# Performance work log

Hardware: AMD Instinct MI355X
Metric: run time of the kernel (lower is better)

Reference implementation:

```python
"""Hybrid decoder trunk: DEPTH post-norm (DeepNorm) layers, each a single mixer sub-layer with
parallel head groups: forgetting attention (FoX), chunkwise retention (RetNet) and stick-breaking
attention, all reading the same residual-stream input through one combined input projection,
each branch gated by SiLU(gate), concatenated over head groups into one output projection.

Inputs:
  x           (BATCH, SEQ, D_MODEL)
  w_in        (DEPTH, D_MODEL, 4*D_MIX + N_FOX_HEADS)   columns: [q | k | v | gate | forget-gate logits]
  b_fgate     (DEPTH, N_FOX_HEADS)
  ret_gn_gain (DEPTH, D_RET)
  w_out       (DEPTH, D_MIX, D_MODEL)
  ln_gain     (DEPTH, D_MODEL)
  ln_bias     (DEPTH, D_MODEL)
Output: (BATCH, SEQ, D_MODEL)
"""
import jax, jax.numpy as jnp
from jax import lax

D_MODEL = 1024
BATCH = 16
SEQ = 2048
DEPTH = 2

HEAD_DIM = 64
N_FOX_HEADS = 6
N_RET_HEADS = 6
N_SB_HEADS = 4
N_HEADS = N_FOX_HEADS + N_RET_HEADS + N_SB_HEADS
D_MIX = N_HEADS * HEAD_DIM
D_RET = N_RET_HEADS * HEAD_DIM
Q_BLOCK = 128
RET_CHUNK = 128
ROPE_BASE = 10000.0
LN_EPS = 1e-5
GN_EPS = 1e-5
DEEPNORM_ALPHA = (2 * DEPTH) ** 0.25
DEEPNORM_BETA = (8 * DEPTH) ** -0.25
FGATE_BIAS_MEAN = 3.0


def _layernorm(x, gain, bias):
    xf = x.astype(jnp.float32)
    mu = jnp.mean(xf, axis=-1, keepdims=True)
    var = jnp.mean(jnp.square(xf - mu), axis=-1, keepdims=True)
    return ((xf - mu) * lax.rsqrt(var + LN_EPS) * gain + bias).astype(x.dtype)


def _rotary(t, pos):
    half = t.shape[-1] // 2
    inv_freq = 1.0 / (ROPE_BASE ** (jnp.arange(half, dtype=jnp.float32) / half))
    ang = pos[:, None] * inv_freq[None, :]
    cos, sin = jnp.cos(ang), jnp.sin(ang)
    t1, t2 = t[..., :half], t[..., half:]
    return jnp.concatenate([t1 * cos - t2 * sin, t1 * sin + t2 * cos], axis=-1)


def _to_blocks(t, n_blocks, block):
    B, H = t.shape[0], t.shape[1]
    t = t.reshape((B, H, n_blocks, block) + t.shape[3:])
    return jnp.moveaxis(t, 2, 0)


def _from_blocks(o):
    nb, B, H, blk, d = o.shape
    return o.transpose(1, 0, 3, 2, 4).reshape(B, nb * blk, H * d)


def _fox_attention(q, k, v, c):
    B, H, S, d = q.shape
    nb = S // Q_BLOCK
    scale = d ** -0.5
    k_pos = jnp.arange(S)

    def block(args):
        qi, ci, i = args
        q_pos = i * Q_BLOCK + jnp.arange(Q_BLOCK)
        s = jnp.einsum('bhqd,bhkd->bhqk', qi, k).astype(jnp.float32) * scale
        s = s + ci[..., None] - c[:, :, None, :]
        s = jnp.where(k_pos[None, :] <= q_pos[:, None], s, -jnp.inf)
        p = jax.nn.softmax(s, axis=-1)
        return jnp.einsum('bhqk,bhkd->bhqd', p.astype(v.dtype), v)

    o = lax.map(block, (_to_blocks(q, nb, Q_BLOCK), _to_blocks(c, nb, Q_BLOCK), jnp.arange(nb)))
    return _from_blocks(o)


def _stick_breaking(q, k, v):
    B, H, S, d = q.shape
    nb = S // Q_BLOCK
    scale = d ** -0.5
    k_pos = jnp.arange(S)

    def block(args):
        qi, i = args
        q_pos = i * Q_BLOCK + jnp.arange(Q_BLOCK)
        z = jnp.einsum('bhqd,bhkd->bhqk', qi, k).astype(jnp.float32) * scale
        strict = k_pos[None, :] < q_pos[:, None]
        log_rem = jnp.where(strict, jax.nn.log_sigmoid(-z), 0.0)
        tail = lax.cumsum(log_rem, axis=3, reverse=True) - log_rem
        log_a = jax.nn.log_sigmoid(z) + tail
        a = jnp.where(strict, jnp.exp(log_a), 0.0)
        return jnp.einsum('bhqk,bhkd->bhqd', a.astype(v.dtype), v)

    o = lax.map(block, (_to_blocks(q, nb, Q_BLOCK), jnp.arange(nb)))
    return _from_blocks(o)


def _retention(q, k, v, gn_gain):
    B, H, S, d = q.shape
    C = RET_CHUNK
    nc = S // C
    pos = jnp.arange(S, dtype=jnp.float32)
    q = _rotary(q, pos)
    k = _rotary(k, pos) * (d ** -0.5)
    log_g = jnp.log(1.0 - 2.0 ** (-5.0 - jnp.arange(H, dtype=jnp.float32)))
    idx = jnp.arange(C, dtype=jnp.float32)
    diff = idx[:, None] - idx[None, :]
    intra_decay = jnp.where(diff >= 0, jnp.exp(jnp.maximum(diff, 0.0)[None] * log_g[:, None, None]), 0.0)
    query_decay = jnp.exp((idx[None, :] + 1.0) * log_g[:, None])
    key_decay = jnp.exp((C - 1.0 - idx[None, :]) * log_g[:, None])
    chunk_decay = jnp.exp(C * log_g)

    def step(state, inp):
        qc, kc, vc = inp
        scores = jnp.einsum('bhnd,bhmd->bhnm', qc, kc) * intra_decay
        o = jnp.einsum('bhnm,bhmv->bhnv', scores, vc)
        o = o + jnp.einsum('bhnd,bhdv->bhnv', qc, state) * query_decay[:, :, None]
        new_state = chunk_decay[:, None, None] * state + jnp.einsum(
            'bhmd,bhmv->bhdv', kc * key_decay[:, :, None], vc)
        return new_state, o

    state0 = jnp.zeros((B, H, d, d), jnp.float32)
    _, o = lax.scan(step, state0, (_to_blocks(q, nc, C), _to_blocks(k, nc, C), _to_blocks(v, nc, C)))
    o = o.transpose(1, 0, 3, 2, 4)
    o = o.reshape(B, S, H, d)
    mu = jnp.mean(o, axis=-1, keepdims=True)
    var = jnp.mean(jnp.square(o - mu), axis=-1, keepdims=True)
    o = (o - mu) * lax.rsqrt(var + GN_EPS) * gn_gain.astype(jnp.float32).reshape(H, d)
    return o.reshape(B, S, H * d)


def _hybrid_layer(x, w_in, b_fgate, gn_gain, w_out, ln_gain, ln_bias):
    B, S, _ = x.shape
    proj = jnp.einsum('bsd,de->bse', x, w_in)
    q = proj[..., :D_MIX]
    k = proj[..., D_MIX:2 * D_MIX]
    v = proj[..., 2 * D_MIX:3 * D_MIX]
    gate = proj[..., 3 * D_MIX:4 * D_MIX]
    f_logit = (proj[..., 4 * D_MIX:] + b_fgate).astype(jnp.float32)

    def heads(t):
        return t.reshape(B, S, N_HEADS, HEAD_DIM).transpose(0, 2, 1, 3)

    q, k, v = heads(q), heads(k), heads(v)
    f0, f1 = 0, N_FOX_HEADS
    r0, r1 = N_FOX_HEADS, N_FOX_HEADS + N_RET_HEADS

    c = lax.cumsum(jax.nn.log_sigmoid(f_logit), axis=1).transpose(0, 2, 1)
    o_fox = _fox_attention(q[:, f0:f1], k[:, f0:f1], v[:, f0:f1], c)
    o_ret = _retention(q[:, r0:r1].astype(jnp.float32), k[:, r0:r1].astype(jnp.float32),
                       v[:, r0:r1].astype(jnp.float32), gn_gain).astype(x.dtype)
    o_sb = _stick_breaking(q[:, r1:], k[:, r1:], v[:, r1:])

    y = jnp.concatenate([o_fox.astype(x.dtype), o_ret, o_sb.astype(x.dtype)], axis=-1) * jax.nn.silu(gate)
    out = jnp.einsum('bse,ed->bsd', y, w_out)
    return _layernorm(DEEPNORM_ALPHA * x + out, ln_gain, ln_bias)


def setup_inputs(seed: int = 0) -> dict:
    key = jax.random.key(seed)
    ks = jax.random.split(key, 10)
    std_in = D_MODEL ** -0.5
    x = jax.random.normal(ks[0], (BATCH, SEQ, D_MODEL), jnp.float32)
    w_qk = jax.random.normal(ks[1], (DEPTH, D_MODEL, 2 * D_MIX), jnp.float32) * std_in
    w_v = jax.random.normal(ks[2], (DEPTH, D_MODEL, D_MIX), jnp.float32) * (std_in * DEEPNORM_BETA)
    w_g = jax.random.normal(ks[3], (DEPTH, D_MODEL, D_MIX), jnp.float32) * std_in
    w_f = jax.random.normal(ks[4], (DEPTH, D_MODEL, N_FOX_HEADS), jnp.float32) * std_in
    w_in = jnp.concatenate([w_qk, w_v, w_g, w_f], axis=-1)
    b_fgate = FGATE_BIAS_MEAN + jax.random.normal(ks[5], (DEPTH, N_FOX_HEADS), jnp.float32)
    ret_gn_gain = 1.0 + 0.02 * jax.random.normal(ks[6], (DEPTH, D_RET), jnp.float32)
    w_out = jax.random.normal(ks[7], (DEPTH, D_MIX, D_MODEL), jnp.float32) * (D_MIX ** -0.5 * DEEPNORM_BETA)
    ln_gain = 1.0 + 0.02 * jax.random.normal(ks[8], (DEPTH, D_MODEL), jnp.float32)
    ln_bias = 0.02 * jax.random.normal(ks[9], (DEPTH, D_MODEL), jnp.float32)
    return {'x': x, 'w_in': w_in, 'b_fgate': b_fgate, 'ret_gn_gain': ret_gn_gain,
            'w_out': w_out, 'ln_gain': ln_gain, 'ln_bias': ln_bias}


def reference(x, w_in, b_fgate, ret_gn_gain, w_out, ln_gain, ln_bias):
    for layer in range(DEPTH):
        x = _hybrid_layer(x, w_in[layer], b_fgate[layer], ret_gn_gain[layer],
                          w_out[layer], ln_gain[layer], ln_bias[layer])
    return x
```

## Files before the change

### kernel.hip

```cpp
#include <hip/hip_runtime.h>
#include <hip/hip_cooperative_groups.h>
#include <cstdio>
#include <cstdint>
#include <cmath>
namespace cg = cooperative_groups;
namespace pg8 {
#define PG8_LAS __attribute__((address_space(3)))
typedef unsigned short bf16_t;
typedef short bf16x8 __attribute__((ext_vector_type(8)));
typedef float f32x4 __attribute__((ext_vector_type(4)));
typedef unsigned u32x4 __attribute__((ext_vector_type(4)));
constexpr int BM = 256, BK = 64, HALF = 128, HTB = HALF * BK * 2  , STAGE_BYTES = 8 * HTB, NXCD = 8, WGM = 8;

__host__ __device__ __forceinline__ int lds_byte(int r, int c) { const int st = (r >> 4) * 2 + (c >> 5), rr = r & 15, cc = c & 31, ob = rr * 64 + cc * 2; return st * 1024 + (ob ^ (((ob >> 9) & 1) << 5)); }
__host__ __device__ __forceinline__ void stage_rc(int b, int& R, int& C) { const int st = b / 1024, sb = b % 1024, swz = sb ^ (((sb >> 9) & 1) << 5); R = (st >> 1) * 16 + swz / 64; C = (st & 1) * 32 + (swz % 64) / 2; }
__host__ __device__ __forceinline__ int perm32(int rho) { const int n = rho >> 4, i = rho & 15; return 8 * (i >> 2) + 4 * n + (i & 3); }

struct Unit { int pm, pn; };
struct Gemm { const bf16_t* A; const bf16_t* Bt; int M, N, K; };

struct StaticOrder {
    int nM, nN, nwg, G, c;
    __host__ __device__ void init(int M, int N, int G_, int c_) { nM = M / BM; nN = N / BM; nwg = nM * nN; G = G_; c = c_; }
    __host__ __device__ bool next(int i, Unit& u) const {
// ... 68 lines not shown
            const int colg = u.pn * BM + bj * HALF + wc * 32, col0 = colg + 8 * fq, head = colg >> 6;
            const bool isrot = (head >= 6 && head < 12) || (head >= 22 && head < 28);
            const float sc = (head < 6 || (head >= 12 && head < 16)) ? 0.125f * 1.4426950408889634f : (head >= 16 ? 0.125f : 1.f);
            const bool issc = (head < 6 || (head >= 12 && head < 16));
            const int i0 = ((colg & 63) + 8 * fq) >> 1;
#pragma unroll
            for (int ai = 0; ai < 2; ++ai)
#pragma unroll
                for (int m = 0; m < 4; ++m) {
                    const int row = row0 + ai * HALF + m * 16;
                    f32x4 v0 = acc[ai][bj][m][0], v1 = acc[ai][bj][m][1];
                    if (isrot) {
                        const int pos = row & 2047;
                        const f32x4 c = *(const f32x4*)(rope + pos * 32 + i0), s = *(const f32x4*)(rope + 2048 * 32 + pos * 32 + i0);
                        f32x4 w0, w1;
                        w0[0] = (v0[0] * c[0] - v0[1] * s[0]) * sc; w0[1] = (v0[0] * s[0] + v0[1] * c[0]) * sc;
                        w0[2] = (v0[2] * c[1] - v0[3] * s[1]) * sc; w0[3] = (v0[2] * s[1] + v0[3] * c[1]) * sc;
                        w1[0] = (v1[0] * c[2] - v1[1] * s[2]) * sc; w1[1] = (v1[0] * s[2] + v1[1] * c[2]) * sc;
                        w1[2] = (v1[2] * c[3] - v1[3] * s[3]) * sc; w1[3] = (v1[2] * s[3] + v1[3] * c[3]) * sc;
                        v0 = w0; v1 = w1;
                    }
                    if (issc) { v0 = v0 * sc; v1 = v1 * sc; }
                    u32x4 w; w.x = cvt_pk_bf16(v0[0], v0[1]); w.y = cvt_pk_bf16(v0[2], v0[3]); w.z = cvt_pk_bf16(v1[0], v1[1]); w.w = cvt_pk_bf16(v1[2], v1[3]);
                    *(u32x4*)(O + (size_t)row * 4096 + col0) = w;
                }
        }
    }
};
template <class Epi, class Sched, bool ALIGN_EPI = false, bool SP2 = false>
__device__ __forceinline__ void gemm_phase(PG8_LAS unsigned char* lds, const Gemm g, const Sched& S, const Epi& E) {
    int tid = threadIdx.x; asm volatile("" : "+v"(tid));
    const int wid = __builtin_amdgcn_readfirstlane(tid >> 6), lane = tid & 63, wr = wid >> 2, wc = wid & 3, fr = lane & 15, fq = lane >> 4;
    const int K = g.K, nt = K / BK;
    unsigned voffA[2], voffB[2];
#pragma unroll
    for (int i = 0; i < 2; ++i) { int R, C; stage_rc(tid * 16 + i * 8192, R, C); const int Rb = Epi::PERM ? ((R & ~31) + perm32(R & 31)) : R;
        voffA[i] = (unsigned)(R * K + C) * 2u; voffB[i] = (unsigned)(Rb * K + C) * 2u; }
    const size_t kstep = (size_t)(BK * 2);
    const size_t hstep = (size_t)HALF * K * 2;
    const size_t tstep = 2 * hstep;
    const unsigned ldsw = (unsigned)wid * 1024u;
    const int aoff = lds_byte(wr * 64 + fr, fq * 8), boff = lds_byte(wc * 32 + fr, fq * 8);
#define PG8_SA(b, h) (((b) * 2 + (h)) * HTB)
#define PG8_SB(b, h) ((4 + (b) * 2 + (h)) * HTB)
#define PG8_STAGE(bufoff, gbase, voff) do { _Pragma("unroll") for (int _i = 0; _i < 2; ++_i) \
        __builtin_amdgcn_global_load_lds((const unsigned*)((const char*)(gbase) + (voff)[_i]), (PG8_LAS unsigned*)(lds + (bufoff) + ldsw + _i * 8192), 16, 0, 0); } while (0)
#define PG8_LDA(dst, b, h) do { _Pragma("unroll") for (int m = 0; m < 4; ++m) _Pragma("unroll") for (int k = 0; k < 2; ++k) dst[m][k] = *(const PG8_LAS bf16x8*)(lds + PG8_SA(b, h) + aoff + m * 2048 + k * 1024); } while (0)
// ... 212 lines not shown
    }
    __syncthreads();
}

__device__ __forceinline__ void fgate_cumsum(const Params& P, int l) {
    int tid = threadIdx.x; asm volatile("" : "+v"(tid));
    const int lane = tid & 63, wave = tid >> 6;
    const int gw = blockIdx.x * 8 + wave;
    if (gw >= NB * HF) return;
    const int b = gw / HF, h = gw % HF; const float bias = P.b_fgate[l * HF + h];
    const float* fl = (const float*)(P.ws + WS_FLOG) + ((size_t)b * SEQ + lane * 32) * 8 + h;
    float vals[32]; float run = 0.f;
#pragma unroll
    for (int i = 0; i < 32; ++i) { run += logsig_acc(fl[i * 8] + bias); vals[i] = run; }
    float incl = run;
#pragma unroll
    for (int o = 1; o < 64; o <<= 1) { const float t = __shfl_up(incl, o); if (lane >= o) incl += t; }
    const float excl = incl - run;
    float* c = (float*)(P.ws + WS_C) + ((size_t)(b * HF + h)) * SEQ + lane * 32;
#pragma unroll
    for (int i = 0; i < 32; ++i) c[i] = vals[i] + excl;
}

__device__ __forceinline__ void load_row64(const bf16_t* p, float (&f)[64]) {
    const u32x4* q = (const u32x4*)p;
#pragma unroll
    for (int i = 0; i < 8; ++i) { const u32x4 u = q[i];
        f[8 * i + 0] = bflo(u.x); f[8 * i + 1] = bfhi(u.x); f[8 * i + 2] = bflo(u.y); f[8 * i + 3] = bfhi(u.y);
        f[8 * i + 4] = bflo(u.z); f[8 * i + 5] = bfhi(u.z); f[8 * i + 6] = bflo(u.w); f[8 * i + 7] = bfhi(u.w); }
}
__device__ __forceinline__ void unpack8(const u32x4 u, float (&f)[8]) {
    f[0] = bflo(u.x); f[1] = bfhi(u.x); f[2] = bflo(u.y); f[3] = bfhi(u.y); f[4] = bflo(u.z); f[5] = bfhi(u.z); f[6] = bflo(u.w); f[7] = bfhi(u.w);
}
__device__ __forceinline__ float dot64(const float (&q)[64], const bf16_t* krow) {
    float dot = 0.f;
#pragma unroll
    for (int i = 0; i < 8; ++i) { float k[8]; unpack8(((const u32x4*)krow)[i], k);
#pragma unroll
        for (int e = 0; e < 8; ++e) dot += q[8 * i + e] * k[e]; }
    return dot;
}
__device__ __forceinline__ void axpy64(float (&o)[32], float f, float p, const bf16_t* vrow) {
#pragma unroll
    for (int i = 0; i < 4; ++i) { float v[8]; unpack8(((const u32x4*)vrow)[i], v);
#pragma unroll
        for (int e = 0; e < 8; ++e) o[8 * i + e] = o[8 * i + e] * f + p * v[e]; }
}
__device__ __forceinline__ void naive_mixers(const Params& P, int l) {
    const bf16_t* qkvg = (const bf16_t*)(P.ws + WS_QKVG);
    const float* cc = (const float*)(P.ws + WS_C);
    bf16_t* Y = (bf16_t*)(P.ws + WS_Y);
    for (int it = blockIdx.x * 512 + threadIdx.x; it < NB * 16 * SEQ * 2; it += gridDim.x * 512) {
        const int dh = it & 1, t = (it >> 1) % SEQ, hh = (it / (SEQ * 2)) % 16, b = it / (SEQ * 32);
        { const int ty = hh < HF ? 1 : (hh < HF + HR ? 2 : 4); if (MIX_MASK & ty) continue; }
        const bf16_t* base = qkvg + (size_t)b * SEQ * NQ + hh * 64;
        float q[64], o[32];
        load_row64(base + (size_t)t * NQ, q);
#pragma unroll
        for (int d = 0; d < 32; ++d) o[d] = 0.f;
        if (hh < HF) {
            const float* c = cc + (size_t)(b * HF + hh) * SEQ; const float ct = c[t];
            float m = -INFINITY, lsum = 0.f;
            for (int s = 0; s <= t; ++s) {
                const float sc = dot64(q, base + (size_t)s * NQ + 1024) * 0.125f + ct - c[s];
                const float mn = fmaxf(m, sc), f = expf(m - mn), p = expf(sc - mn);
                lsum = lsum * f + p; m = mn;
                axpy64(o, f, p, base + (size_t)s * NQ + 2048 + dh * 32);
            }
            const float inv = 1.f / lsum;
#pragma unroll
            for (int d = 0; d < 32; ++d) o[d] *= inv;
        } else if (hh < HF + HR) {
            const int hr = hh - HF; const float lg = logf(1.f - exp2f(-5.f - (float)hr));
            for (int s = 0; s <= t; ++s) {
                const float w = dot64(q, base + (size_t)s * NQ + 1024) * expf((float)(t - s) * lg);
                axpy64(o, 1.f, w, base + (size_t)s * NQ + 2048 + dh * 32);
            }
            float mu = 0.f;
#pragma unroll
            for (int d = 0; d < 32; ++d) mu += o[d];
            float var = 0.f;
            mu = (mu + __shfl_xor(mu, 1)) * (1.f / 64.f);
#pragma unroll
            for (int d = 0; d < 32; ++d) { o[d] -= mu; var += o[d] * o[d]; }
            var += __shfl_xor(var, 1);
            const float rs = rsqrtf(var * (1.f / 64.f) + GN_EPS); const float* gg = P.gn_gain + l * (HR * 64) + hr * 64 + dh * 32;
#pragma unroll
            for (int d = 0; d < 32; ++d) o[d] = o[d] * rs * gg[d];
        } else {
            float R = 0.f;
            for (int s = t - 1; s >= 0; --s) {
                const float z = dot64(q, base + (size_t)s * NQ + 1024) * 0.125f, ls = logsig_acc(z), a = expf(ls + R); R += ls - z;
                axpy64(o, 1.f, a, base + (size_t)s * NQ + 2048 + dh * 32);
            }
        }
        const bf16_t* gr = base + (size_t)t * NQ + 3072 + dh * 32;
        bf16_t* yr = Y + ((size_t)b * SEQ + t) * DM + hh * 64 + dh * 32;
#pragma unroll
        for (int i = 0; i < 4; ++i) { float g[8], gt[8]; unpack8(((const u32x4*)gr)[i], gt);
#pragma unroll
            for (int e = 0; e < 8; ++e) g[e] = o[8 * i + e] * gt[e] / (1.f + expf(-gt[e]));
            u32x4 w; w.x = pk2(g[0], g[1]); w.y = pk2(g[2], g[3]); w.z = pk2(g[4], g[5]); w.w = pk2(g[6], g[7]); ((u32x4*)yr)[i] = w; }
    }
}

typedef short bf16x8 __attribute__((ext_vector_type(8)));
typedef short s16x4 __attribute__((ext_vector_type(4)));
typedef float f32x16 __attribute__((ext_vector_type(16)));
typedef float f32x2_t __attribute__((ext_vector_type(2)));
typedef __bf16 bf16x2_t __attribute__((ext_vector_type(2)));
__device__ __forceinline__ unsigned cvtpk(float lo, float hi) { f32x2_t v = {lo, hi}; bf16x2_t b = __builtin_convertvector(v, bf16x2_t); return __builtin_bit_cast(unsigned, b); }
#define PACK8(P, B) __builtin_bit_cast(bf16x8, (u32x4){cvtpk(P[B], P[B + 1]), cvtpk(P[B + 2], P[B + 3]), cvtpk(P[B + 4], P[B + 5]), cvtpk(P[B + 6], P[B + 7])})
#define MFMA32(a, b, c) __builtin_amdgcn_mfma_f32_32x32x16_bf16((a), (b), (c), 0, 0, 0)
typedef short v4i16_t __attribute__((ext_vector_type(4)));
__device__ __forceinline__ s16x4 vtr(const bf16_t* p) { return __builtin_bit_cast(s16x4, __builtin_amdgcn_ds_read_tr16_b64_v4i16((__attribute__((address_space(3))) v4i16_t*)p)); }
__device__ __forceinline__ int crow(int r, int hi) { return (r & 3) + 8 * (r >> 2) + 4 * hi; }
constexpr int KP = 72, VP = 68, SP = 68;
constexpr int L_K = 0, L_V = L_K + 2 * 64 * KP * 2, L_C2 = L_V + 2 * 64 * KP * 2, L_WSF = L_C2 + SEQ * 4, L_STG = L_WSF + 8 * 64 * 4, L_FLG = L_STG + 8 * 32 * SP * 4, L_QW = L_FLG + 64, L_KT = L_QW + 16, L_ST = L_KT + 2 * 64 * KP * 2, L_MIX_END = L_ST + 64 * KP * 2;
static_assert(L_MIX_END <= LDS_BYTES, "mixer LDS map");
constexpr float C2S = 0.125f * 1.4426950408889634f;
constexpr float FOX_THR = 6.f;
constexpr float SB_CUT = -160.f;

template <int MODE> __device__ __forceinline__ void attn_unit(const Params& P, int l, int b, int hh, int qb_arg, unsigned char* lds) {
    int tid = threadIdx.x; asm volatile("" : "+v"(tid));
    const int lane = tid & 63, wave = __builtin_amdgcn_readfirstlane(tid >> 6), r32 = lane & 31, hi = lane >> 5;
    const bf16_t* base = (const bf16_t*)(P.ws + WS_QKVG) + (size_t)b * SEQ * NQ + hh * 64;
    bf16_t* Ks = (bf16_t*)(lds + L_K); bf16_t* Vt = (bf16_t*)(lds + L_V); float* c2s = (float*)(lds + L_C2);
    bf16_t* Ktt = (bf16_t*)(lds + L_KT); bf16_t* St = (bf16_t*)(lds + L_ST);
    float* wsf = (float*)(lds + L_WSF) + wave * 64; float* stg = (float*)(lds + L_STG) + wave * (32 * SP);
    const float lg2 = (MODE == 2) ? log2f(1.f - exp2f(-5.f - (float)(hh - HF))) : 0.f;
    f32x16 sacc;
#pragma unroll
    for (int r = 0; r < 16; ++r) sacc[r] = 0.f;
  for (int qb = (MODE == 2 ? 0 : qb_arg); qb <= (MODE == 2 ? 7 : qb_arg); ++qb) {
    const int q0 = qb * 256, qw0 = q0 + wave * 32, t = qw0 + r32;
    const int NT = (MODE == 2) ? 4 : 4 * (qb + 1);
    __syncthreads();
    float ct2 = 0.f;
    if (MODE == 0) {
        const float* cg_ = (const float*)(P.ws + WS_C) + (size_t)(b * HF + hh) * SEQ;
        for (int i = tid; i < q0 + 256; i += 512) c2s[i] = cg_[i] * LOG2E;
        ct2 = cg_[t] * LOG2E;
    }
    bf16x8 qf[4];
#pragma unroll
    for (int d0 = 0; d0 < 4; ++d0) qf[d0] = *(const bf16x8*)(base + (size_t)t * NQ + d0 * 16 + hi * 8);
    const int lk_key = tid >> 3, lk_ch = tid & 7, lv_key = tid & 63, lv_ch = tid >> 6;
    const bf16_t* kg = base + 1024 + (size_t)lk_key * NQ + lk_ch * 8;
    const bf16_t* vg = base + 2048 + (size_t)lk_key * NQ + lk_ch * 8;
    const int kt0 = (MODE != 2) ? NT - 1 : 4 * qb, kstep = (MODE != 2) ? -1 : 1;
    u32x4 kreg[2], vreg[2];
#pragma unroll
    for (int u = 0; u < 2; ++u) { kreg[u] = *(const u32x4*)(kg + (size_t)(kt0 + u * kstep) * 64 * NQ); vreg[u] = *(const u32x4*)(vg + (size_t)(kt0 + u * kstep) * 64 * NQ); }
    const int i16 = lane & 15, tq = i16 >> 2, tp = i16 & 3, tb = (lane >> 4) & 1;
    f32x16 o0, o1;
#pragma unroll
    for (int r = 0; r < 16; ++r) { o0[r] = 0.f; o1[r] = 0.f; }
    if (MODE == 2) {
        if (qb > 0) {
#pragma unroll
            for (int d0 = 0; d0 < 4; ++d0) {
                const bf16x8 s0 = *(const bf16x8*)(St + r32 * KP + d0 * 16 + hi * 8), s1 = *(const bf16x8*)(St + (32 + r32) * KP + d0 * 16 + hi * 8);
                o0 = MFMA32(qf[d0], s0, o0); o1 = MFMA32(qf[d0], s1, o1);
            }
            if (hi == 0) wsf[r32] = __builtin_amdgcn_exp2f((float)(t - q0) * lg2);
            __builtin_amdgcn_wave_barrier();
#pragma unroll
            for (int g = 0; g < 4; ++g) { const f32x4 a = *(const f32x4*)(wsf + 8 * g + 4 * hi);
#pragma unroll
                for (int j = 0; j < 4; ++j) { o0[4 * g + j] *= a[j]; o1[4 * g + j] *= a[j]; } }
            __builtin_amdgcn_wave_barrier();
            if (wave < 4) { const float gC = __builtin_amdgcn_exp2f(256.f * lg2);
#pragma unroll
                for (int r = 0; r < 16; ++r) sacc[r] *= gC; }
        }
    }
    float m_run = 0.f, lsum = 0.f, R = 0.f; bool first = true;
    bool wdone = false;
    volatile int* flg = (volatile int*)(lds + L_FLG);
    bool stop = false;
    for (int it0 = 0; it0 < NT && !stop; it0 += 2) {
#pragma unroll
      for (int u = 0; u < 2; ++u) {
        const int it = it0 + u;
        const int kt = kt0 + kstep * it;
        if (MODE == 1) { if (lane == 0) flg[(it & 1) * 8 + wave] = wdone ? 1 : 0; }
        bf16_t* Kb = Ks + (it & 1) * (64 * KP); bf16_t* Vb = Vt + (it & 1) * (64 * KP); bf16_t* Vd = Ktt + (it & 1) * (64 * KP);
        *(u32x4*)(Kb + lk_key * KP + lk_ch * 8) = kreg[u];
        *(u32x4*)(Vb + lk_key * KP + lk_ch * 8) = vreg[u];
        if (MODE == 2) {
            const float f = __builtin_amdgcn_exp2f((float)(q0 + 256 - (64 * kt + lk_key)) * lg2); const u32x4 vr = vreg[u]; u32x4 w;
            w.x = cvtpk(bflo(vr.x) * f, bfhi(vr.x) * f); w.y = cvtpk(bflo(vr.y) * f, bfhi(vr.y) * f); w.z = cvtpk(bflo(vr.z) * f, bfhi(vr.z) * f); w.w = cvtpk(bflo(vr.w) * f, bfhi(vr.w) * f);
            *(u32x4*)(Vd + lk_key * KP + lk_ch * 8) = w;
        }
        __syncthreads();
        if (MODE == 1) { int alld = 1;
#pragma unroll
            for (int w = 0; w < 8; ++w) alld &= flg[(it & 1) * 8 + w];
            if (alld) { stop = true; break; } }
        if (it + 2 < NT) { kreg[u] = *(const u32x4*)(kg + (size_t)(kt + 2 * kstep) * 64 * NQ); vreg[u] = *(const u32x4*)(vg + (size_t)(kt + 2 * kstep) * 64 * NQ); }
        if (64 * kt <= qw0 + 31 && !(MODE == 1 && wdone)) {
            f32x16 p0, p1;
            const int key0 = 64 * kt + 4 * hi;
            if (MODE == 0) {
                const float* cs = c2s + key0; const float bm = ct2 - m_run;
#pragma unroll
                for (int g = 0; g < 4; ++g) { const f32x4 ca = *(const f32x4*)(cs + 8 * g), cb = *(const f32x4*)(cs + 32 + 8 * g);
#pragma unroll
                    for (int j = 0; j < 4; ++j) { p0[4 * g + j] = bm - ca[j]; p1[4 * g + j] = bm - cb[j]; } }
            } else {
#pragma unroll
                for (int r = 0; r < 16; ++r) { p0[r] = 0.f; p1[r] = 0.f; }
            }
#pragma unroll
            for (int d0 = 0; d0 < 4; ++d0) {
                const bf16x8 ka = *(const bf16x8*)(Kb + r32 * KP + d0 * 16 + hi * 8), kb2 = *(const bf16x8*)(Kb + (32 + r32) * KP + d0 * 16 + hi * 8);
                p0 = MFMA32(ka, qf[d0], p0); p1 = MFMA32(kb2, qf[d0], p1);
            }
            if (MODE == 0) {
                if (64 * kt + 63 > qw0) {
#pragma unroll
                    for (int r = 0; r < 16; ++r) { const int key = key0 + (r & 3) + 8 * (r >> 2); if (key > t) p0[r] = -INFINITY; if (key + 32 > t) p1[r] = -INFINITY; }
                }
                float mx = fmaxf(p0[0], p1[0]);
#pragma unroll
                for (int r = 1; r < 16; ++r) mx = fmaxf(mx, fmaxf(p0[r], p1[r]));
                mx = fmaxf(mx, __shfl_xor(mx, 32));
                if (first || __any(mx > FOX_THR)) {
// ... 62 lines not shown
              for (int blk = 0; blk < 2; ++blk)
#pragma unroll
                for (int s = 0; s < 2; ++s) {
                    const bf16x8 pf = blk ? PACK8(p1, 8 * s) : PACK8(p0, 8 * s);
                    const bf16_t* vp = vbase + (blk * 32 + 16 * s) * KP;
                    const s16x4 a0 = vtr(vp), a1 = vtr(vp + 8 * KP), b0 = vtr(vp + 32), b1 = vtr(vp + 8 * KP + 32);
                    o0 = MFMA32(pf, __builtin_shufflevector(a0, a1, 0, 1, 2, 3, 4, 5, 6, 7), o0);
                    o1 = MFMA32(pf, __builtin_shufflevector(b0, b1, 0, 1, 2, 3, 4, 5, 6, 7), o1);
                } }
        }
        if (MODE == 2 && wave < 4) {
            const bf16_t* ka_base = Kb + (8 * hi + tq) * KP + 32 * (wave & 1) + 16 * tb + 4 * tp;
            const bf16_t* vb_base = Vd + (8 * hi + tq) * KP + 32 * (wave >> 1) + 16 * tb + 4 * tp;
#pragma unroll
            for (int ks = 0; ks < 4; ++ks) {
                const s16x4 a0 = vtr(ka_base + (16 * ks) * KP), a1 = vtr(ka_base + (16 * ks + 4) * KP), v0 = vtr(vb_base + (16 * ks) * KP), v1 = vtr(vb_base + (16 * ks + 4) * KP);
                sacc = MFMA32(__builtin_shufflevector(a0, a1, 0, 1, 2, 3, 4, 5, 6, 7), __builtin_shufflevector(v0, v1, 0, 1, 2, 3, 4, 5, 6, 7), sacc);
            }
        }
      }
    }
    u32x2 gts[8];
#pragma unroll
    for (int i = 0; i < 8; ++i) gts[i] = *(const u32x2*)(base + (size_t)(qw0 + i * 4 + (lane >> 4)) * NQ + 3072 + (lane & 15) * 4);
    if (MODE == 0) {
        lsum += __shfl_xor(lsum, 32);
        if (hi == 0) wsf[r32] = 1.f / lsum;
        __builtin_amdgcn_wave_barrier();
    }
#pragma unroll
    for (int g = 0; g < 4; ++g) {
        f32x4 a = {1.f, 1.f, 1.f, 1.f};
        if (MODE == 0) a = *(const f32x4*)(wsf + 8 * g + 4 * hi);
#pragma unroll
        for (int j = 0; j < 4; ++j) { const int row = 8 * g + 4 * hi + j; stg[row * SP + r32] = o0[4 * g + j] * a[j]; stg[row * SP + 32 + r32] = o1[4 * g + j] * a[j]; }
    }
    __builtin_amdgcn_wave_barrier();
    bf16_t* Y = (bf16_t*)(P.ws + WS_Y) + ((size_t)b * SEQ + qw0) * DM + hh * 64;
    const float* gg = P.gn_gain + l * (HR * 64) + (MODE == 2 ? (hh - HF) * 64 : 0);
#pragma unroll
    for (int i = 0; i < 8; ++i) {
        const int row = i * 4 + (lane >> 4), ch = lane & 15;
        f32x4 ov = *(const f32x4*)(stg + row * SP + ch * 4);
        if (MODE == 2) {
            float s = (ov[0] + ov[1]) + (ov[2] + ov[3]);
            s += __shfl_xor(s, 1); s += __shfl_xor(s, 2); s += __shfl_xor(s, 4); s += __shfl_xor(s, 8);
            const float mu = s * (1.f / 64.f); ov = ov - mu;
            float v2 = (ov[0] * ov[0] + ov[1] * ov[1]) + (ov[2] * ov[2] + ov[3] * ov[3]);
            v2 += __shfl_xor(v2, 1); v2 += __shfl_xor(v2, 2); v2 += __shfl_xor(v2, 4); v2 += __shfl_xor(v2, 8);
            const float rs = rsqrtf(v2 * (1.f / 64.f) + GN_EPS); const f32x4 gv = *(const f32x4*)(gg + ch * 4);
            ov = ov * rs * gv;
        }
        const u32x2 gt = gts[i];
        const float g0 = bflo(gt.x), g1 = bfhi(gt.x), g2 = bflo(gt.y), g3 = bfhi(gt.y);
        u32x2 w; w.x = cvtpk(ov[0] * g0 / (1.f + __expf(-g0)), ov[1] * g1 / (1.f + __expf(-g1))); w.y = cvtpk(ov[2] * g2 / (1.f + __expf(-g2)), ov[3] * g3 / (1.f + __expf(-g3)));
        *(u32x2*)(Y + (size_t)row * DM + ch * 4) = w;
    }
    if (MODE == 2 && wave < 4 && qb < 7) {
        bf16_t* sp = St + (32 * (wave >> 1) + r32) * KP + 32 * (wave & 1) + 4 * hi;
#pragma unroll
        for (int g = 0; g < 4; ++g) { u32x2 w; w.x = cvtpk(sacc[4 * g], sacc[4 * g + 1]); w.y = cvtpk(sacc[4 * g + 2], sacc[4 * g + 3]); *(u32x2*)(sp + 8 * g) = w; }
    }
  }
}

__device__ __forceinline__ void mixer_phase(const Params& P, int l, unsigned char* lds, int slot, int tmask = 7) {
    unsigned* ctr = (unsigned*)(P.ws + WS_CTR) + 16 * slot;
    volatile int* qw = (volatile int*)(lds + L_QW);
    for (;;) {
        __syncthreads();
        if (threadIdx.x == 0) qw[0] = (int)atomicAdd(ctr, 1u);
        __syncthreads();
        const int u = qw[0];
        if (u >= 96 + 8 * 160) break;
        if (u < 96) { if (tmask & 2) attn_unit<2>(P, l, u / 6, HF + u % 6, 0, lds); }
        else { const int v = u - 96, qb = 7 - v / 160, idx = v % 160;
            if (idx < 96) { if (tmask & 1) attn_unit<0>(P, l, idx / 6, idx % 6, qb, lds); }
            else { if (tmask & 4) attn_unit<1>(P, l, (idx - 96) / 4, HF + HR + (idx - 96) % 4, qb, lds); } }
    }
    __syncthreads();
}

__device__ __forceinline__ void phase4(const Params& P, int l, unsigned char* lds) {
    int tid = threadIdx.x; asm volatile("" : "+v"(tid));
    const int lane = tid & 63, wave = tid >> 6;
    const int gw = blockIdx.x * 8 + wave, NGW = gridDim.x * 8;
    float* wfs = (float*)lds;
    if (l + 1 < NL) { stage_wf(P, l + 1, wfs); }
    __syncthreads();
    const float* gp = P.ln_gain + l * DM; const float* bp = P.ln_bias + l * DM;
    f32x4 g[4], bb[4];
#pragma unroll
    for (int j = 0; j < 4; ++j) { g[j] = ((const f32x4*)gp)[lane + 64 * j]; bb[j] = ((const f32x4*)bp)[lane + 64 * j]; }
    for (int m = gw; m < MTOK; m += NGW) {
        f32x4* xr = (f32x4*)(P.out + (size_t)m * DM) + lane; f32x4 v[4]; float s = 0.f;
#pragma unroll
        for (int j = 0; j < 4; ++j) { v[j] = xr[64 * j]; s += (v[j].x + v[j].y) + (v[j].z + v[j].w); }
        const float mean = wave_sum(s) * (1.f / DM); float s2 = 0.f;
#pragma unroll
        for (int j = 0; j < 4; ++j) { v[j] = v[j] - mean; s2 += (v[j].x * v[j].x + v[j].y * v[j].y) + (v[j].z * v[j].z + v[j].w * v[j].w); }
        const float rstd = rsqrtf(wave_sum(s2) * (1.f / DM) + LN_EPS);
#pragma unroll
        for (int j = 0; j < 4; ++j) { v[j] = v[j] * rstd * g[j] + bb[j]; xr[64 * j] = v[j]; }
        if (l + 1 < NL) row_emit(v, (bf16_t*)(P.ws + WS_XB) + (size_t)m * DM, wfs, (float*)(P.ws + WS_FLOG) + (size_t)m * 8, lane);
    }
    __syncthreads();
}

#if NAIVE_MIX
__global__ void __launch_bounds__(512) naive_mix_kernel(Params P, int l) { naive_mixers(P, l); }
#endif
__global__ void __launch_bounds__(512) hybrid_fwd(Params P) {
    extern __shared__ __attribute__((aligned(16))) unsigned char lds[];
    cg::grid_group grid = cg::this_grid();
    unsigned char* ws = P.ws;
    const int lo = P.ph_lo, hi = P.ph_hi;
#define RUN(k) (lo <= (k) && (k) < hi)
#define SEAM(k) do { if (RUN(k) && RUN((k) + 1)) grid.sync(); } while (0)
    if (RUN(0)) phase0(P, lds);
    SEAM(0);
#pragma unroll
    for (int l = 0; l < NL; ++l) {
        if (RUN(1 + 4 * l)) {
          fgate_cumsum(P, l);
          pg8::Gemm g{(const bf16_t*)(ws + WS_XB), (const bf16_t*)(ws + WS_WIN) + (size_t)l * NQ * DM, MTOK, NQ, DM};
          pg8::StaticOrder S; S.init(MTOK, NQ, (int)gridDim.x, (int)blockIdx.x);
          pg8::EpiInProj E{(bf16_t*)(ws + WS_QKVG), (const float*)(ws + WS_ROPE)};
          pg8::gemm_phase<pg8::EpiInProj, pg8::StaticOrder, true, true>((PG8_LAS unsigned char*)lds, g, S, E);
#ifdef PROBE_GEMM2
          grid.sync(); pg8::gemm_phase<pg8::EpiInProj, pg8::StaticOrder, true, true>((PG8_LAS unsigned char*)lds, g, S, E);
#endif
        }
        SEAM(1 + 4 * l);
        if (RUN(2 + 4 * l)) { mixer_phase(P, l, lds, l);
#ifdef PROBE_MIX2
            grid.sync(); mixer_phase(P, l, lds, 2 + l, PROBE_MIX2);
#endif
        }
        SEAM(2 + 4 * l);
        if (RUN(3 + 4 * l)) {
          pg8::Gemm g{(const bf16_t*)(ws + WS_Y), (const bf16_t*)(ws + WS_WOUT) + (size_t)l * DM * DM, MTOK, DM, DM};
          pg8::StaticOrder S; S.init(MTOK, DM, (int)gridDim.x, (int)blockIdx.x);
          pg8::EpiResid E{l == 0 ? P.x : P.out, P.out, DM, DN_ALPHA};
          pg8::gemm_phase<pg8::EpiResid, pg8::StaticOrder, true, true>((PG8_LAS unsigned char*)lds, g, S, E); }
        SEAM(3 + 4 * l);
        if (RUN(4 + 4 * l)) phase4(P, l, lds);
        SEAM(4 + 4 * l);
    }
#undef RUN
#undef SEAM
}

extern "C" void kernel_launch(void* const* d_in, const int* in_sizes, int n_in, void* d_out, int out_size, void* d_ws, size_t ws_size, hipStream_t stream) {
    static int grid_blocks = 0;
    if (grid_blocks == 0) {
        if (n_in != 7 || out_size != MTOK * DM || ws_size < WS_END) { fprintf(stderr, "kernel_launch: unexpected shapes (n_in %d out %d ws %zu)\n", n_in, out_size, ws_size); grid_blocks = -1; return; }
        int dev = 0, cus = 0, per_cu = 0;
        (void)hipGetDevice(&dev);
        (void)hipDeviceGetAttribute(&cus, hipDeviceAttributeMultiprocessorCount, dev);
        if (hipFuncSetAttribute((const void*)hybrid_fwd, hipFuncAttributeMaxDynamicSharedMemorySize, LDS_BYTES) != hipSuccess) { fprintf(stderr, "kernel_launch: hipFuncSetAttribute failed\n"); grid_blocks = -1; return; }
        if (hipOccupancyMaxActiveBlocksPerMultiprocessor(&per_cu, (const void*)hybrid_fwd, 512, LDS_BYTES) != hipSuccess || per_cu < 1) { fprintf(stderr, "kernel_launch: occupancy query failed (%d)\n", per_cu); per_cu = 1; (void)hipGetLastError(); }
        grid_blocks = cus * per_cu;
    }
    if (grid_blocks < 0) return;
    Params p{};
    p.x = (const float*)d_in[0]; p.w_in = (const float*)d_in[1]; p.b_fgate = (const float*)d_in[2]; p.gn_gain = (const float*)d_in[3];
    p.w_out = (const float*)d_in[4]; p.ln_gain = (const float*)d_in[5]; p.ln_bias = (const float*)d_in[6];
    p.out = (float*)d_out; p.ws = (unsigned char*)d_ws;
#if NAIVE_MIX
    const int cuts[4] = {0, 3, 7, 9};
    for (int i = 0; i < 3; ++i) {
        p.ph_lo = cuts[i]; p.ph_hi = cuts[i + 1];
        void* args[] = {&p};
        hipError_t e = hipLaunchCooperativeKernel((const void*)hybrid_fwd, dim3(grid_blocks), dim3(512), args, LDS_BYTES, stream);
        if (e != hipSuccess) fprintf(stderr, "cooperative launch failed: %s (grid %d)\n", hipGetErrorString(e), grid_blocks);
        if (i < 2) hipLaunchKernelGGL(naive_mix_kernel, dim3(grid_blocks), dim3(512), 0, stream, p, i);
    }
#else
    p.ph_lo = 0; p.ph_hi = 9;
    void* args[] = {&p};
    hipError_t e = hipLaunchCooperativeKernel((const void*)hybrid_fwd, dim3(grid_blocks), dim3(512), args, LDS_BYTES, stream);
    if (e != hipSuccess) fprintf(stderr, "cooperative launch failed: %s (grid %d)\n", hipGetErrorString(e), grid_blocks);
#endif
}
```

Before: 1.504 ms.

## Add XCD-hierarchical grid barrier, head-major QKVG layout, deeper attention prefetch

Replaces the cooperative grid.sync between phases with a custom two-level barrier that counts arrivals per XCD before a top-level rendezvous, to cut grid-wide synchronisation cost. The input-projection epilogue now writes Q/K/V/gate in a head-major layout so attention tiles read contiguous 64-wide rows. The attention loop prefetches RS=4 tiles ahead, including the forget-gate cumsum values, instead of staging the whole cumsum in LDS. It also uses a lighter LDS-only barrier and pulls the next work-queue atomic early. The naive mixer fallback is removed. The custom barrier adds spin-timeout logic and correctness risk around memory ordering.

```diff
diff --git a/kernel.hip b/kernel.hip
--- a/kernel.hip
+++ b/kernel.hip
@@ -114,7 +114,7 @@
                     }
                     if (issc) { v0 = v0 * sc; v1 = v1 * sc; }
                     u32x4 w; w.x = cvt_pk_bf16(v0[0], v0[1]); w.y = cvt_pk_bf16(v0[2], v0[3]); w.z = cvt_pk_bf16(v1[0], v1[1]); w.w = cvt_pk_bf16(v1[2], v1[3]);
-                    *(u32x4*)(O + (size_t)row * 4096 + col0) = w;
+                    *(u32x4*)(O + ((size_t)((row >> 11) * 64 + head) * 2048 + (row & 2047)) * 64 + (col0 & 63)) = w;
                 }
         }
     }
@@ -373,88 +373,6 @@
     for (int i = 0; i < 32; ++i) c[i] = vals[i] + excl;
 }
 
-__device__ __forceinline__ void load_row64(const bf16_t* p, float (&f)[64]) {
-    const u32x4* q = (const u32x4*)p;
-#pragma unroll
-    for (int i = 0; i < 8; ++i) { const u32x4 u = q[i];
-        f[8 * i + 0] = bflo(u.x); f[8 * i + 1] = bfhi(u.x); f[8 * i + 2] = bflo(u.y); f[8 * i + 3] = bfhi(u.y);
-        f[8 * i + 4] = bflo(u.z); f[8 * i + 5] = bfhi(u.z); f[8 * i + 6] = bflo(u.w); f[8 * i + 7] = bfhi(u.w); }
-}
-__device__ __forceinline__ void unpack8(const u32x4 u, float (&f)[8]) {
-    f[0] = bflo(u.x); f[1] = bfhi(u.x); f[2] = bflo(u.y); f[3] = bfhi(u.y); f[4] = bflo(u.z); f[5] = bfhi(u.z); f[6] = bflo(u.w); f[7] = bfhi(u.w);
-}
-__device__ __forceinline__ float dot64(const float (&q)[64], const bf16_t* krow) {
-    float dot = 0.f;
-#pragma unroll
-    for (int i = 0; i < 8; ++i) { float k[8]; unpack8(((const u32x4*)krow)[i], k);
-#pragma unroll
-        for (int e = 0; e < 8; ++e) dot += q[8 * i + e] * k[e]; }
-    return dot;
-}
-__device__ __forceinline__ void axpy64(float (&o)[32], float f, float p, const bf16_t* vrow) {
-#pragma unroll
-    for (int i = 0; i < 4; ++i) { float v[8]; unpack8(((const u32x4*)vrow)[i], v);
-#pragma unroll
-        for (int e = 0; e < 8; ++e) o[8 * i + e] = o[8 * i + e] * f + p * v[e]; }
-}
-__device__ __forceinline__ void naive_mixers(const Params& P, int l) {
-    const bf16_t* qkvg = (const bf16_t*)(P.ws + WS_QKVG);
-    const float* cc = (const float*)(P.ws + WS_C);
-    bf16_t* Y = (bf16_t*)(P.ws + WS_Y);
-    for (int it = blockIdx.x * 512 + threadIdx.x; it < NB * 16 * SEQ * 2; it += gridDim.x * 512) {
-        const int dh = it & 1, t = (it >> 1) % SEQ, hh = (it / (SEQ * 2)) % 16, b = it / (SEQ * 32);
-        { const int ty = hh < HF ? 1 : (hh < HF + HR ? 2 : 4); if (MIX_MASK & ty) continue; }
-        const bf16_t* base = qkvg + (size_t)b * SEQ * NQ + hh * 64;
-        float q[64], o[32];
-        load_row64(base + (size_t)t * NQ, q);
-#pragma unroll
-        for (int d = 0; d < 32; ++d) o[d] = 0.f;
-        if (hh < HF) {
-            const float* c = cc + (size_t)(b * HF + hh) * SEQ; const float ct = c[t];
-            float m = -INFINITY, lsum = 0.f;
-            for (int s = 0; s <= t; ++s) {
-                const float sc = dot64(q, base + (size_t)s * NQ + 1024) * 0.125f + ct - c[s];
-                const float mn = fmaxf(m, sc), f = expf(m - mn), p = expf(sc - mn);
-                lsum = lsum * f + p; m = mn;
-                axpy64(o, f, p, base + (size_t)s * NQ + 2048 + dh * 32);
-            }
-            const float inv = 1.f / lsum;
-#pragma unroll
-            for (int d = 0; d < 32; ++d) o[d] *= inv;
-        } else if (hh < HF + HR) {
-            const int hr = hh - HF; const float lg = logf(1.f - exp2f(-5.f - (float)hr));
-            for (int s = 0; s <= t; ++s) {
-                const float w = dot64(q, base + (size_t)s * NQ + 1024) * expf((float)(t - s) * lg);
-                axpy64(o, 1.f, w, base + (size_t)s * NQ + 2048 + dh * 32);
-            }
-            float mu = 0.f;
-#pragma unroll
-            for (int d = 0; d < 32; ++d) mu += o[d];
-            float var = 0.f;
-            mu = (mu + __shfl_xor(mu, 1)) * (1.f / 64.f);
-#pragma unroll
-            for (int d = 0; d < 32; ++d) { o[d] -= mu; var += o[d] * o[d]; }
-            var += __shfl_xor(var, 1);
-            const float rs = rsqrtf(var * (1.f / 64.f) + GN_EPS); const float* gg = P.gn_gain + l * (HR * 64) + hr * 64 + dh * 32;
-#pragma unroll
-            for (int d = 0; d < 32; ++d) o[d] = o[d] * rs * gg[d];
-        } else {
-            float R = 0.f;
-            for (int s = t - 1; s >= 0; --s) {
-                const float z = dot64(q, base + (size_t)s * NQ + 1024) * 0.125f, ls = logsig_acc(z), a = expf(ls + R); R += ls - z;
-                axpy64(o, 1.f, a, base + (size_t)s * NQ + 2048 + dh * 32);
-            }
-        }
-        const bf16_t* gr = base + (size_t)t * NQ + 3072 + dh * 32;
-        bf16_t* yr = Y + ((size_t)b * SEQ + t) * DM + hh * 64 + dh * 32;
-#pragma unroll
-        for (int i = 0; i < 4; ++i) { float g[8], gt[8]; unpack8(((const u32x4*)gr)[i], gt);
-#pragma unroll
-            for (int e = 0; e < 8; ++e) g[e] = o[8 * i + e] * gt[e] / (1.f + expf(-gt[e]));
-            u32x4 w; w.x = pk2(g[0], g[1]); w.y = pk2(g[2], g[3]); w.z = pk2(g[4], g[5]); w.w = pk2(g[6], g[7]); ((u32x4*)yr)[i] = w; }
-    }
-}
-
 typedef short bf16x8 __attribute__((ext_vector_type(8)));
 typedef short s16x4 __attribute__((ext_vector_type(4)));
 typedef float f32x16 __attribute__((ext_vector_type(16)));
@@ -470,13 +388,18 @@
 constexpr int L_K = 0, L_V = L_K + 2 * 64 * KP * 2, L_C2 = L_V + 2 * 64 * KP * 2, L_WSF = L_C2 + SEQ * 4, L_STG = L_WSF + 8 * 64 * 4, L_FLG = L_STG + 8 * 32 * SP * 4, L_QW = L_FLG + 64, L_KT = L_QW + 16, L_ST = L_KT + 2 * 64 * KP * 2, L_MIX_END = L_ST + 64 * KP * 2;
 static_assert(L_MIX_END <= LDS_BYTES, "mixer LDS map");
 constexpr float C2S = 0.125f * 1.4426950408889634f;
+#ifndef RS
+#define RS 4
+#endif
+#define TILE_BARRIER() asm volatile("s_waitcnt lgkmcnt(0)\n\ts_barrier" ::: "memory")
 constexpr float FOX_THR = 6.f;
 constexpr float SB_CUT = -160.f;
 
 template <int MODE> __device__ __forceinline__ void attn_unit(const Params& P, int l, int b, int hh, int qb_arg, unsigned char* lds) {
     int tid = threadIdx.x; asm volatile("" : "+v"(tid));
     const int lane = tid & 63, wave = __builtin_amdgcn_readfirstlane(tid >> 6), r32 = lane & 31, hi = lane >> 5;
-    const bf16_t* base = (const bf16_t*)(P.ws + WS_QKVG) + (size_t)b * SEQ * NQ + hh * 64;
+    const bf16_t* base = (const bf16_t*)(P.ws + WS_QKVG) + ((size_t)(b * 64 + hh) * SEQ) * 64;
+    constexpr size_t KOFF = (size_t)16 * SEQ * 64, VOFF = 2 * KOFF, GOFF = 3 * KOFF;
     bf16_t* Ks = (bf16_t*)(lds + L_K); bf16_t* Vt = (bf16_t*)(lds + L_V); float* c2s = (float*)(lds + L_C2);
     bf16_t* Ktt = (bf16_t*)(lds + L_KT); bf16_t* St = (bf16_t*)(lds + L_ST);
     float* wsf = (float*)(lds + L_WSF) + wave * 64; float* stg = (float*)(lds + L_STG) + wave * (32 * SP);
@@ -487,23 +410,20 @@
   for (int qb = (MODE == 2 ? 0 : qb_arg); qb <= (MODE == 2 ? 7 : qb_arg); ++qb) {
     const int q0 = qb * 256, qw0 = q0 + wave * 32, t = qw0 + r32;
     const int NT = (MODE == 2) ? 4 : 4 * (qb + 1);
-    __syncthreads();
+    if (MODE == 2 && qb > 0) __syncthreads();
     float ct2 = 0.f;
-    if (MODE == 0) {
-        const float* cg_ = (const float*)(P.ws + WS_C) + (size_t)(b * HF + hh) * SEQ;
-        for (int i = tid; i < q0 + 256; i += 512) c2s[i] = cg_[i] * LOG2E;
-        ct2 = cg_[t] * LOG2E;
-    }
+    const float* cg_ = (const float*)(P.ws + WS_C) + (size_t)(b * HF + (MODE == 0 ? hh : 0)) * SEQ;
+    if (MODE == 0) ct2 = cg_[t] * LOG2E;
     bf16x8 qf[4];
 #pragma unroll
-    for (int d0 = 0; d0 < 4; ++d0) qf[d0] = *(const bf16x8*)(base + (size_t)t * NQ + d0 * 16 + hi * 8);
+    for (int d0 = 0; d0 < 4; ++d0) qf[d0] = *(const bf16x8*)(base + (size_t)t * 64 + d0 * 16 + hi * 8);
     const int lk_key = tid >> 3, lk_ch = tid & 7, lv_key = tid & 63, lv_ch = tid >> 6;
-    const bf16_t* kg = base + 1024 + (size_t)lk_key * NQ + lk_ch * 8;
-    const bf16_t* vg = base + 2048 + (size_t)lk_key * NQ + lk_ch * 8;
+    const bf16_t* kg = base + KOFF + (size_t)lk_key * 64 + lk_ch * 8;
+    const bf16_t* vg = base + VOFF + (size_t)lk_key * 64 + lk_ch * 8;
     const int kt0 = (MODE != 2) ? NT - 1 : 4 * qb, kstep = (MODE != 2) ? -1 : 1;
-    u32x4 kreg[2], vreg[2];
-#pragma unroll
-    for (int u = 0; u < 2; ++u) { kreg[u] = *(const u32x4*)(kg + (size_t)(kt0 + u * kstep) * 64 * NQ); vreg[u] = *(const u32x4*)(vg + (size_t)(kt0 + u * kstep) * 64 * NQ); }
+    u32x4 kreg[RS], vreg[RS]; float creg[RS];
+#pragma unroll
+    for (int u = 0; u < RS; ++u) { creg[u] = 0.f; if (MODE == 0 && tid < 64) creg[u] = cg_[64 * (kt0 + u * kstep) + tid]; kreg[u] = *(const u32x4*)(kg + (size_t)(kt0 + u * kstep) * 64 * 64); vreg[u] = *(const u32x4*)(vg + (size_t)(kt0 + u * kstep) * 64 * 64); }
     const int i16 = lane & 15, tq = i16 >> 2, tp = i16 & 3, tb = (lane >> 4) & 1;
     f32x16 o0, o1;
 #pragma unroll
@@ -531,31 +451,33 @@
     bool wdone = false;
     volatile int* flg = (volatile int*)(lds + L_FLG);
     bool stop = false;
-    for (int it0 = 0; it0 < NT && !stop; it0 += 2) {
-#pragma unroll
-      for (int u = 0; u < 2; ++u) {
+    for (int it0 = 0; it0 < NT && !stop; it0 += RS) {
+#pragma unroll
+      for (int u = 0; u < RS; ++u) {
         const int it = it0 + u;
         const int kt = kt0 + kstep * it;
         if (MODE == 1) { if (lane == 0) flg[(it & 1) * 8 + wave] = wdone ? 1 : 0; }
         bf16_t* Kb = Ks + (it & 1) * (64 * KP); bf16_t* Vb = Vt + (it & 1) * (64 * KP); bf16_t* Vd = Ktt + (it & 1) * (64 * KP);
         *(u32x4*)(Kb + lk_key * KP + lk_ch * 8) = kreg[u];
         *(u32x4*)(Vb + lk_key * KP + lk_ch * 8) = vreg[u];
+        if (MODE == 0 && tid < 64) c2s[(it & 1) * 64 + tid] = creg[u] * LOG2E;
         if (MODE == 2) {
             const float f = __builtin_amdgcn_exp2f((float)(q0 + 256 - (64 * kt + lk_key)) * lg2); const u32x4 vr = vreg[u]; u32x4 w;
             w.x = cvtpk(bflo(vr.x) * f, bfhi(vr.x) * f); w.y = cvtpk(bflo(vr.y) * f, bfhi(vr.y) * f); w.z = cvtpk(bflo(vr.z) * f, bfhi(vr.z) * f); w.w = cvtpk(bflo(vr.w) * f, bfhi(vr.w) * f);
             *(u32x4*)(Vd + lk_key * KP + lk_ch * 8) = w;
         }
-        __syncthreads();
+        TILE_BARRIER();
         if (MODE == 1) { int alld = 1;
 #pragma unroll
             for (int w = 0; w < 8; ++w) alld &= flg[(it & 1) * 8 + w];
             if (alld) { stop = true; break; } }
-        if (it + 2 < NT) { kreg[u] = *(const u32x4*)(kg + (size_t)(kt + 2 * kstep) * 64 * NQ); vreg[u] = *(const u32x4*)(vg + (size_t)(kt + 2 * kstep) * 64 * NQ); }
+        if (it + RS < NT) { if (MODE == 0 && tid < 64) creg[u] = cg_[64 * (kt + RS * kstep) + tid];
+            kreg[u] = *(const u32x4*)(kg + (size_t)(kt + RS * kstep) * 64 * 64); vreg[u] = *(const u32x4*)(vg + (size_t)(kt + RS * kstep) * 64 * 64); }
         if (64 * kt <= qw0 + 31 && !(MODE == 1 && wdone)) {
             f32x16 p0, p1;
             const int key0 = 64 * kt + 4 * hi;
             if (MODE == 0) {
-                const float* cs = c2s + key0; const float bm = ct2 - m_run;
+                const float* cs = c2s + (it & 1) * 64 + 4 * hi; const float bm = ct2 - m_run;
 #pragma unroll
                 for (int g = 0; g < 4; ++g) { const f32x4 ca = *(const f32x4*)(cs + 8 * g), cb = *(const f32x4*)(cs + 32 + 8 * g);
 #pragma unroll
@@ -664,7 +586,7 @@
     }
     u32x2 gts[8];
 #pragma unroll
-    for (int i = 0; i < 8; ++i) gts[i] = *(const u32x2*)(base + (size_t)(qw0 + i * 4 + (lane >> 4)) * NQ + 3072 + (lane & 15) * 4);
+    for (int i = 0; i < 8; ++i) gts[i] = *(const u32x2*)(base + GOFF + (size_t)(qw0 + i * 4 + (lane >> 4)) * 64 + (lane & 15) * 4);
     if (MODE == 0) {
         lsum += __shfl_xor(lsum, 32);
         if (hi == 0) wsf[r32] = 1.f / lsum;
@@ -709,12 +631,15 @@
 __device__ __forceinline__ void mixer_phase(const Params& P, int l, unsigned char* lds, int slot, int tmask = 7) {
     unsigned* ctr = (unsigned*)(P.ws + WS_CTR) + 16 * slot;
     volatile int* qw = (volatile int*)(lds + L_QW);
+    int nxt = 0;
+    if (threadIdx.x == 0) nxt = (int)atomicAdd(ctr, 1u);
     for (;;) {
         __syncthreads();
-        if (threadIdx.x == 0) qw[0] = (int)atomicAdd(ctr, 1u);
+        if (threadIdx.x == 0) qw[0] = nxt;
         __syncthreads();
         const int u = qw[0];
         if (u >= 96 + 8 * 160) break;
+        if (threadIdx.x == 0) nxt = (int)atomicAdd(ctr, 1u);
         if (u < 96) { if (tmask & 2) attn_unit<2>(P, l, u / 6, HF + u % 6, 0, lds); }
         else { const int v = u - 96, qb = 7 - v / 160, idx = v % 160;
             if (idx < 96) { if (tmask & 1) attn_unit<0>(P, l, idx / 6, idx % 6, qb, lds); }
@@ -749,16 +674,89 @@
     __syncthreads();
 }
 
-#if NAIVE_MIX
-__global__ void __launch_bounds__(512) naive_mix_kernel(Params P, int l) { naive_mixers(P, l); }
-#endif
+#define LAS __attribute__((address_space(3)))
+#define XB_TMO      128
+#define XB_XCNT(j)  (256  + 64 * (j))
+#define XB_XSUB(j)  (1280 + 64 * (j))
+#define XB_XGEN(j)  (2304 + 64 * (j))
+#define XB_TOP      3328
+#define XB_TOPGEN   3392
+#define XCD_BAR_WORDS 3456
+#define XB_SPIN_CAP (1u << 18)
+
+__device__ __forceinline__ unsigned xb_ld(unsigned* p)              { return __hip_atomic_load(p, __ATOMIC_RELAXED, __HIP_MEMORY_SCOPE_AGENT); }
+__device__ __forceinline__ unsigned xb_add(unsigned* p, unsigned v) { return __hip_atomic_fetch_add(p, v, __ATOMIC_RELAXED, __HIP_MEMORY_SCOPE_AGENT); }
+__device__ __forceinline__ unsigned xb_xcc_id() { return (unsigned)__builtin_amdgcn_s_getreg((3 << 11) | 20) & 0xFu; }
+#define XB_SPIN(cond, bar) do { unsigned _sp = 0; while (cond) { __builtin_amdgcn_s_sleep(1); \
+    if ((++_sp & 255u) == 0u) { if (xb_ld(&(bar)[XB_TMO])) break; if (_sp > XB_SPIN_CAP) { atomicAdd(&(bar)[XB_TMO], 1u); break; } } } } while (0)
+
+struct XcdBarrier {
+    unsigned* bar; unsigned x;
+    volatile LAS unsigned* st;
+};
+
+__device__ __forceinline__ XcdBarrier xcd_barrier_post(unsigned* bar, volatile LAS unsigned* st) {
+    XcdBarrier b; b.bar = bar; b.x = xb_xcc_id(); b.st = st;
+    if (threadIdx.x == 0) (void)xb_add(&bar[XB_XCNT(b.x)], 1u);
+    return b;
+}
+__device__ __forceinline__ void xcd_barrier_complete(unsigned* bar, unsigned x, unsigned& nloc, unsigned& nx) {
+    const unsigned G = gridDim.x * gridDim.y * gridDim.z;
+    unsigned sum, cnt, mine, sp = 0u;
+    for (;;) {
+        sum = 0u; cnt = 0u; mine = 0u;
+#pragma unroll
+        for (unsigned j = 0; j < 16; ++j) { const unsigned c = xb_ld(&bar[XB_XCNT(j)]); sum += c; cnt += (c > 0u) ? 1u : 0u; mine = (j == x) ? c : mine; }
+        if (sum == G) break;
+        __builtin_amdgcn_s_sleep(1);
+        if ((++sp & 255u) == 0u) { if (xb_ld(&bar[XB_TMO])) break; if (sp > XB_SPIN_CAP) { atomicAdd(&bar[XB_TMO], 1u); break; } }
+    }
+    nloc = mine > 0u ? mine : 1u; nx = cnt > 0u ? cnt : 1u;
+}
+
+__device__ __forceinline__ void xcd_barrier(const XcdBarrier& b) {
+    asm volatile("s_waitcnt vmcnt(0)" ::: "memory");
+    __syncthreads();
+    if (threadIdx.x == 0) {
+        unsigned* bar = b.bar;
+        __builtin_amdgcn_s_waitcnt(0);
+        unsigned nloc = b.st[0], nx = b.st[1];
+        if (nloc == 0u) { xcd_barrier_complete(bar, b.x, nloc, nx); b.st[0] = nloc; b.st[1] = nx; }
+        const unsigned old = xb_add(&bar[XB_XSUB(b.x)], 1u);
+        const unsigned gen = old / nloc;
+        if (old + 1u == (gen + 1u) * nloc) {
+            __builtin_amdgcn_fence(__ATOMIC_RELEASE, "agent");
+            asm volatile("s_waitcnt vmcnt(0)" ::: "memory");
+            const unsigned og = xb_add(&bar[XB_TOP], 1u);
+            const unsigned tg = og / nx;
+            if (og + 1u == (tg + 1u) * nx) xb_add(&bar[XB_TOPGEN], 1u);
+            else XB_SPIN(xb_ld(&bar[XB_TOPGEN]) == tg, bar);
+            __builtin_amdgcn_fence(__ATOMIC_ACQUIRE, "agent");
+            xb_add(&bar[XB_XGEN(b.x)], 1u);
+            asm volatile("s_waitcnt vmcnt(0)" ::: "memory");
+        } else {
+            XB_SPIN(xb_ld(&bar[XB_XGEN(b.x)]) == gen, bar);
+            __builtin_amdgcn_fence(__ATOMIC_ACQUIRE, "agent");
+            asm volatile("s_waitcnt vmcnt(0)" ::: "memory");
+        }
+    }
+    __syncthreads();
+}
+
+
 __global__ void __launch_bounds__(512) hybrid_fwd(Params P) {
     extern __shared__ __attribute__((aligned(16))) unsigned char lds[];
     cg::grid_group grid = cg::this_grid();
     unsigned char* ws = P.ws;
     const int lo = P.ph_lo, hi = P.ph_hi;
 #define RUN(k) (lo <= (k) && (k) < hi)
-#define SEAM(k) do { if (RUN(k) && RUN((k) + 1)) grid.sync(); } while (0)
+    unsigned* gbar = (unsigned*)(ws + WS_CTR) + 4096;
+    volatile LAS unsigned* bst = (volatile LAS unsigned*)((LAS unsigned char*)lds + (LDS_BYTES - 16));
+    if (threadIdx.x < 2) bst[threadIdx.x] = 0u;
+    if (blockIdx.x == 0) for (int i = threadIdx.x; i < XCD_BAR_WORDS; i += 512) gbar[i] = 0u;
+    __syncthreads();
+    XcdBarrier xb; xb.bar = gbar; xb.x = 0; xb.st = bst;
+#define SEAM(k) do { if (RUN(k) && RUN((k) + 1)) { if ((k) == 0) { grid.sync(); xb = xcd_barrier_post(gbar, bst); } else xcd_barrier(xb); } } while (0)
     if (RUN(0)) phase0(P, lds);
     SEAM(0);
 #pragma unroll
@@ -770,13 +768,13 @@
           pg8::EpiInProj E{(bf16_t*)(ws + WS_QKVG), (const float*)(ws + WS_ROPE)};
           pg8::gemm_phase<pg8::EpiInProj, pg8::StaticOrder, true, true>((PG8_LAS unsigned char*)lds, g, S, E);
 #ifdef PROBE_GEMM2
-          grid.sync(); pg8::gemm_phase<pg8::EpiInProj, pg8::StaticOrder, true, true>((PG8_LAS unsigned char*)lds, g, S, E);
+          xcd_barrier(xb); pg8::gemm_phase<pg8::EpiInProj, pg8::StaticOrder, true, true>((PG8_LAS unsigned char*)lds, g, S, E);
 #endif
         }
         SEAM(1 + 4 * l);
         if (RUN(2 + 4 * l)) { mixer_phase(P, l, lds, l);
 #ifdef PROBE_MIX2
-            grid.sync(); mixer_phase(P, l, lds, 2 + l, PROBE_MIX2);
+            xcd_barrier(xb); mixer_phase(P, l, lds, 2 + l, PROBE_MIX2);
 #endif
         }
         SEAM(2 + 4 * l);
@@ -789,6 +787,9 @@
         if (RUN(4 + 4 * l)) phase4(P, l, lds);
         SEAM(4 + 4 * l);
     }
+#ifdef PROBE_SYNC
+    for (int i = 0; i < 20; ++i) xcd_barrier(xb);
+#endif
 #undef RUN
 #undef SEAM
 }
@@ -809,19 +810,8 @@
     p.x = (const float*)d_in[0]; p.w_in = (const float*)d_in[1]; p.b_fgate = (const float*)d_in[2]; p.gn_gain = (const float*)d_in[3];
     p.w_out = (const float*)d_in[4]; p.ln_gain = (const float*)d_in[5]; p.ln_bias = (const float*)d_in[6];
     p.out = (float*)d_out; p.ws = (unsigned char*)d_ws;
-#if NAIVE_MIX
-    const int cuts[4] = {0, 3, 7, 9};
-    for (int i = 0; i < 3; ++i) {
-        p.ph_lo = cuts[i]; p.ph_hi = cuts[i + 1];
-        void* args[] = {&p};
-        hipError_t e = hipLaunchCooperativeKernel((const void*)hybrid_fwd, dim3(grid_blocks), dim3(512), args, LDS_BYTES, stream);
-        if (e != hipSuccess) fprintf(stderr, "cooperative launch failed: %s (grid %d)\n", hipGetErrorString(e), grid_blocks);
-        if (i < 2) hipLaunchKernelGGL(naive_mix_kernel, dim3(grid_blocks), dim3(512), 0, stream, p, i);
-    }
-#else
     p.ph_lo = 0; p.ph_hi = 9;
     void* args[] = {&p};
     hipError_t e = hipLaunchCooperativeKernel((const void*)hybrid_fwd, dim3(grid_blocks), dim3(512), args, LDS_BYTES, stream);
     if (e != hipSuccess) fprintf(stderr, "cooperative launch failed: %s (grid %d)\n", hipGetErrorString(e), grid_blocks);
-#endif
-}
+}
```

Measured after the change: 1.416 ms. 1.06x faster.
